# Kernel optimization log

Measured on AMD Instinct MI355X. Metric: run time of the kernel, lower is better.

The kernel has to match this reference:

```python
"""One layer of a Hymba-style hybrid decoder trunk with parallel head groups.

Per layer i:
  hn   = RMSNorm(h)
  proj = hn @ w_in[i]  -> columns split into [q | k | v | z | xBC | dt]
  head group A: causal sliding-window (128) grouped-query attention with rotary q/k
                and learned per-head attention sinks, computed in banded 128-blocks
  head group B: Mamba-2 SSD mixer (causal depthwise conv on xBC, grouped B/C,
                chunked scan, D skip, SiLU(z) gate + gated RMSNorm)
  h = h + concat([A, B]) @ w_o[i]
  h = h + ConvGLU(RMSNorm(h))   (up-proj -> causal depthwise conv width 3 -> SiLU gate -> down-proj)
  h = h + sigmoid(h @ Wg + bg) * (p[i] @ Wp)   (per-layer input embedding)
out = RMSNorm(h)

Inputs: x (BATCH, SEQ, D_MODEL) f32, p (DEPTH, BATCH, SEQ, PLE_DIM) f32,
positions (BATCH, SEQ) int32, per-layer parameters stacked over DEPTH.
Output: (BATCH, SEQ, D_MODEL).
"""
import math
import jax
import jax.numpy as jnp
from jax import lax

D_MODEL = 4096
BATCH = 1
SEQ = 16384
DEPTH = 1

PLE_DIM = 256
D_MIX = D_MODEL
D_ATTN = D_MIX // 2
D_SSM = D_MIX - D_ATTN
HEAD_DIM = 64
N_Q_HEADS = D_ATTN // HEAD_DIM
N_KV_HEADS = N_Q_HEADS // 8
Q_PER_KV = N_Q_HEADS // N_KV_HEADS
WINDOW = 128
ROPE_THETA = 10000.0
SSM_HEAD_DIM = 64
N_SSM_HEADS = D_SSM // SSM_HEAD_DIM
SSM_STATE = 128
SSM_GROUPS = 8
HEADS_PER_GROUP = N_SSM_HEADS // SSM_GROUPS
SSM_CONV = 4
CHUNK = 128
D_FF = ((8 * D_MODEL // 3 + 255) // 256) * 256
FFN_CONV = 3
EPS = 1e-6

Q_COLS = N_Q_HEADS * HEAD_DIM
KV_COLS = N_KV_HEADS * HEAD_DIM
XBC_COLS = D_SSM + 2 * SSM_GROUPS * SSM_STATE
D_IN_PROJ = Q_COLS + 2 * KV_COLS + D_SSM + XBC_COLS + N_SSM_HEADS
SPLITS = [Q_COLS, Q_COLS + KV_COLS, Q_COLS + 2 * KV_COLS, Q_COLS + 2 * KV_COLS + D_SSM,
          Q_COLS + 2 * KV_COLS + D_SSM + XBC_COLS]


def rms_norm(x, g):
    xf = x.astype(jnp.float32)
    y = xf * lax.rsqrt(jnp.mean(xf * xf, axis=-1, keepdims=True) + EPS)
    return (y * g.astype(jnp.float32)).astype(x.dtype)


def causal_dwconv(x, w, b):
    K = w.shape[0]
    S = x.shape[1]
    xp = jnp.pad(x, ((0, 0), (K - 1, 0), (0, 0)))
    w = w.astype(x.dtype)
    y = xp[:, 0:S] * w[0]
    for k in range(1, K):
        y = y + xp[:, k:k + S] * w[k]
    return y + b.astype(x.dtype)


def rope(x, positions):
    half = x.shape[-1] // 2
    inv_freq = ROPE_THETA ** (-jnp.arange(half, dtype=jnp.float32) / half)
    ang = positions.astype(jnp.float32)[..., None] * inv_freq
    cos = jnp.cos(ang)[:, :, None, :]
    sin = jnp.sin(ang)[:, :, None, :]
    xf = x.astype(jnp.float32)
    x1, x2 = xf[..., :half], xf[..., half:]
    return jnp.concatenate([x1 * cos - x2 * sin, x2 * cos + x1 * sin], axis=-1).astype(x.dtype)


def sliding_window_attention(q, k, v, sinks):
    B, S = q.shape[0], q.shape[1]
    nb = S // WINDOW
    qb = q.reshape(B, nb, WINDOW, N_KV_HEADS, Q_PER_KV, HEAD_DIM)

    def band(t):
        tp = jnp.pad(t, ((0, 0), (WINDOW, 0), (0, 0), (0, 0)))
        tp = tp.reshape(B, nb + 1, WINDOW, N_KV_HEADS, HEAD_DIM)
        return jnp.concatenate([tp[:, :-1], tp[:, 1:]], axis=2)

    kb, vb = band(k), band(v)
    scores = jnp.einsum('bnqkgd,bnskd->bnkgqs', qb, kb,
                        preferred_element_type=jnp.float32) * (HEAD_DIM ** -0.5)
    qi = jnp.arange(WINDOW)[:, None]
    si = jnp.arange(2 * WINDOW)[None, :]
    diff = qi + WINDOW - si
    in_band = (diff >= 0) & (diff < WINDOW)
    key_pos = (jnp.arange(nb)[:, None] - 1) * WINDOW + jnp.arange(2 * WINDOW)[None, :]
    valid = in_band[None] & (key_pos >= 0)[:, None, :]
    scores = jnp.where(valid[None, :, None, None], scores, -jnp.inf)
    sink = jnp.broadcast_to(
        sinks.astype(jnp.float32).reshape(1, 1, N_KV_HEADS, Q_PER_KV, 1, 1),
        scores.shape[:-1] + (1,))
    probs = jax.nn.softmax(jnp.concatenate([scores, sink], axis=-1), axis=-1)[..., :-1]
    out = jnp.einsum('bnkgqs,bnskd->bnqkgd', probs.astype(v.dtype), vb)
    return out.reshape(B, S, N_Q_HEADS * HEAD_DIM)


def ssd_mixer(z, xbc, dt, conv_w, conv_b, dt_bias, a_log, d_skip, norm_g):
    B, S = z.shape[0], z.shape[1]
    f32 = jnp.float32
    G, R, P, N, L = SSM_GROUPS, HEADS_PER_GROUP, SSM_HEAD_DIM, SSM_STATE, CHUNK
    nc = S // L
    xbc = jax.nn.silu(causal_dwconv(xbc, conv_w, conv_b)).astype(f32)
    xs = xbc[..., :D_SSM]
    bm = xbc[..., D_SSM:D_SSM + G * N]
    cm = xbc[..., D_SSM + G * N:]
    dt = jax.nn.softplus(dt.astype(f32) + dt_bias.astype(f32))
    a = -jnp.exp(a_log.astype(f32)).reshape(G, R)
    x = xs.reshape(B, nc, L, G, R, P)
    dtc = dt.reshape(B, nc, L, G, R)
    xdt = x * dtc[..., None]
    bmat = bm.reshape(B, nc, L, G, N)
    cmat = cm.reshape(B, nc, L, G, N)
    a_cs = jnp.cumsum(jnp.moveaxis(dtc * a, 2, -1), axis=-1)
    li = jnp.arange(L)
    causal = li[:, None] >= li[None, :]
    seg = a_cs[..., :, None] - a_cs[..., None, :]
    decay = jnp.exp(jnp.where(causal, seg, -jnp.inf))
    cb = jnp.einsum('bclgn,bcsgn->bcgls', cmat, bmat)
    w_intra = cb[:, :, :, None] * decay
    y_diag = jnp.einsum('bcgrls,bcsgrp->bclgrp', w_intra, xdt)
    decay_to_end = jnp.moveaxis(jnp.exp(a_cs[..., -1:] - a_cs), -1, 2)
    chunk_states = jnp.einsum('bclgn,bclgrp->bcgrpn', bmat, xdt * decay_to_end[..., None])
    chunk_decay = jnp.exp(a_cs[..., -1])

    def step(state, inp):
        s_c, d_c = inp
        return state * d_c[..., None, None] + s_c, state

    init = jnp.zeros((B, G, R, P, N), f32)
    _, prev = lax.scan(step, init, (jnp.moveaxis(chunk_states, 1, 0), jnp.moveaxis(chunk_decay, 1, 0)))
    prev = jnp.moveaxis(prev, 0, 1)
    decay_in = jnp.moveaxis(jnp.exp(a_cs), -1, 2)[..., None]
    y_off = jnp.einsum('bclgn,bcgrpn->bclgrp', cmat, prev) * decay_in
    y = y_diag + y_off + x * d_skip.astype(f32).reshape(G, R)[:, :, None]
    y = y.reshape(B, S, D_SSM) * jax.nn.silu(z.astype(f32))
    return rms_norm(y, norm_g).astype(z.dtype)


def conv_glu_ffn(h, w_up, conv_w, conv_b, w_down):
    u = causal_dwconv(h @ w_up, conv_w, conv_b)
    gate, up = u[..., :D_FF], u[..., D_FF:]
    return (jax.nn.silu(gate) * up) @ w_down


def setup_inputs(seed: int = 0) -> dict:
    key = jax.random.key(seed)
    ks = jax.random.split(key, 24)
    f32 = jnp.float32

    def nrm(k, shape, scale):
        return jax.random.normal(k, shape, f32) * scale

    x = nrm(ks[0], (BATCH, SEQ, D_MODEL), 1.0)
    p = nrm(ks[1], (DEPTH, BATCH, SEQ, PLE_DIM), 1.0)
    positions = jnp.broadcast_to(jnp.arange(SEQ, dtype=jnp.int32), (BATCH, SEQ))
    norm_mix_g = 1.0 + nrm(ks[2], (DEPTH, D_MODEL), 0.02)
    w_in = nrm(ks[3], (DEPTH, D_MODEL, D_IN_PROJ), D_MODEL ** -0.5)
    attn_sinks = nrm(ks[4], (DEPTH, N_Q_HEADS), 0.5)
    ssm_conv_w = nrm(ks[5], (DEPTH, SSM_CONV, XBC_COLS), SSM_CONV ** -0.5)
    ssm_conv_b = nrm(ks[6], (DEPTH, XBC_COLS), 0.02)
    dt0 = jnp.exp(jax.random.uniform(ks[7], (DEPTH, N_SSM_HEADS), f32,
                                     math.log(1e-3), math.log(1e-1)))
    ssm_dt_bias = dt0 + jnp.log(-jnp.expm1(-dt0))
    ssm_a_log = jnp.log(jax.random.uniform(ks[8], (DEPTH, N_SSM_HEADS), f32, 1.0, 16.0))
    ssm_d = 1.0 + nrm(ks[9], (DEPTH, N_SSM_HEADS), 0.1)
    ssm_norm_g = 1.0 + nrm(ks[10], (DEPTH, D_SSM), 0.02)
    w_o = nrm(ks[11], (DEPTH, D_MIX, D_MODEL), D_MIX ** -0.5)
    norm_ffn_g = 1.0 + nrm(ks[12], (DEPTH, D_MODEL), 0.02)
    w_up = nrm(ks[13], (DEPTH, D_MODEL, 2 * D_FF), D_MODEL ** -0.5)
    ffn_conv_w = nrm(ks[14], (DEPTH, FFN_CONV, 2 * D_FF), FFN_CONV ** -0.5)
    ffn_conv_b = nrm(ks[15], (DEPTH, 2 * D_FF), 0.02)
    w_down = nrm(ks[16], (DEPTH, D_FF, D_MODEL), D_FF ** -0.5)
    ple_gate_w = nrm(ks[17], (DEPTH, D_MODEL, D_MODEL), D_MODEL ** -0.5)
    ple_gate_b = nrm(ks[18], (DEPTH, D_MODEL), 0.01)
    ple_proj = nrm(ks[19], (DEPTH, PLE_DIM, D_MODEL), PLE_DIM ** -0.5)
    norm_final_g = 1.0 + nrm(ks[20], (D_MODEL,), 0.02)
    return {'x': x, 'p': p, 'positions': positions, 'norm_mix_g': norm_mix_g, 'w_in': w_in,
            'attn_sinks': attn_sinks, 'ssm_conv_w': ssm_conv_w, 'ssm_conv_b': ssm_conv_b,
            'ssm_dt_bias': ssm_dt_bias, 'ssm_a_log': ssm_a_log, 'ssm_d': ssm_d,
            'ssm_norm_g': ssm_norm_g, 'w_o': w_o, 'norm_ffn_g': norm_ffn_g, 'w_up': w_up,
            'ffn_conv_w': ffn_conv_w, 'ffn_conv_b': ffn_conv_b, 'w_down': w_down,
            'ple_gate_w': ple_gate_w, 'ple_gate_b': ple_gate_b, 'ple_proj': ple_proj,
            'norm_final_g': norm_final_g}


def reference(x, p, positions, norm_mix_g, w_in, attn_sinks, ssm_conv_w, ssm_conv_b,
              ssm_dt_bias, ssm_a_log, ssm_d, ssm_norm_g, w_o, norm_ffn_g, w_up,
              ffn_conv_w, ffn_conv_b, w_down, ple_gate_w, ple_gate_b, ple_proj,
              norm_final_g):
    B, S = x.shape[0], x.shape[1]
    h = x
    for i in range(DEPTH):
        hn = rms_norm(h, norm_mix_g[i])
        proj = hn @ w_in[i]
        q, k, v, z, xbc, dt = jnp.split(proj, SPLITS, axis=-1)
        q = rope(q.reshape(B, S, N_Q_HEADS, HEAD_DIM), positions)
        k = rope(k.reshape(B, S, N_KV_HEADS, HEAD_DIM), positions)
        v = v.reshape(B, S, N_KV_HEADS, HEAD_DIM)
        y_attn = sliding_window_attention(q, k, v, attn_sinks[i])
        y_ssm = ssd_mixer(z, xbc, dt, ssm_conv_w[i], ssm_conv_b[i], ssm_dt_bias[i],
                          ssm_a_log[i], ssm_d[i], ssm_norm_g[i])
        h = h + jnp.concatenate([y_attn, y_ssm], axis=-1) @ w_o[i]
        h = h + conv_glu_ffn(rms_norm(h, norm_ffn_g[i]), w_up[i], ffn_conv_w[i],
                             ffn_conv_b[i], w_down[i])
        gate = jax.nn.sigmoid((h @ ple_gate_w[i] + ple_gate_b[i]).astype(jnp.float32)).astype(h.dtype)
        h = h + gate * (p[i] @ ple_proj[i])
    return rms_norm(h, norm_final_g)
```

## Files before the change

### kernel.hip

```cpp
#include <hip/hip_runtime.h>
#include <cstdio>
#include <cstdint>
#include <cstring>
namespace pg8 {
#define PG8_LAS __attribute__((address_space(3)))
typedef unsigned short bf16_t;
typedef short bf16x8 __attribute__((ext_vector_type(8)));
typedef float f32x4 __attribute__((ext_vector_type(4)));
typedef unsigned u32x4 __attribute__((ext_vector_type(4)));
typedef int i32x4 __attribute__((ext_vector_type(4)));
constexpr int BM = 256, BK = 64, HALF = 128, HTB = HALF * BK * 2  , STAGE_BYTES = 8 * HTB, NXCD = 8, WGM = 8;

__host__ __device__ __forceinline__ int lds_byte(int r, int c) { const int st = (r >> 4) * 2 + (c >> 5), rr = r & 15, cc = c & 31, ob = rr * 64 + cc * 2; return st * 1024 + (ob ^ (((ob >> 9) & 1) << 5)); }
__host__ __device__ __forceinline__ void stage_rc(int b, int& R, int& C) { const int st = b / 1024, sb = b % 1024, swz = sb ^ (((sb >> 9) & 1) << 5); R = (st >> 1) * 16 + swz / 64; C = (st & 1) * 32 + (swz % 64) / 2; }
__host__ __device__ __forceinline__ int perm32(int rho) { const int n = rho >> 4, i = rho & 15; return 8 * (i >> 2) + 4 * n + (i & 3); }

struct Unit { int pm, pn; };
struct Gemm { const bf16_t* A; const bf16_t* Bt; int M, N, K; size_t a_tstep = 0; };

struct StaticOrder {
    int nM, nN, nwg, G, c;
    __host__ __device__ void init(int M, int N, int G_, int c_) { nM = M / BM; nN = N / BM; nwg = nM * nN; G = G_; c = c_; }
    __host__ __device__ bool next(int i, Unit& u) const {
        const long L = (long)i * G + c; if (L >= nwg) return false;
// ... 634 lines not shown
        if (qd == 0) unsafeAtomicAdd(rss + trow, ss);
    }
    __syncthreads();
}
constexpr int ATT_K = 0, ATT_V = 32768;
__device__ __forceinline__ unsigned off64(unsigned row, unsigned ch) { return 128u * row + 16u * (ch ^ (row & 7)); }
__device__ __forceinline__ s16x4 lds_tr4_64(LAS const unsigned char* tile, unsigned rowbase, unsigned c32, unsigned lane) {
    const unsigned blk = (lane >> 4) & 1, q = (lane & 15) >> 2, p = lane & 3;
    LAS const unsigned char* a = tile + off64(rowbase + q, 4 * c32 + 2 * blk + (p >> 1)) + 8 * (p & 1);
    return __builtin_bit_cast(s16x4, __builtin_amdgcn_ds_read_tr16_b64_v4i16((LAS s16x4*)a));
}
__device__ __forceinline__ void attn_unit(LAS unsigned char* lds, const bf16_t* Q, const bf16_t* Kb, const bf16_t* V, const float* sinks, bf16_t* MIX, int nb, int kv, int tid, int lane, int wave) {
    const int hq = kv * 8 + wave, h = lane >> 5, l31 = lane & 31;
    bf16x8 Qf[4];
#pragma unroll
    for (int ks = 0; ks < 4; ++ks) Qf[ks] = *(const bf16x8*)(Q + (size_t)(128 * nb + l31) * 2048 + hq * 64 + 16 * ks + 8 * h);
#pragma unroll
    for (int j = 0; j < 4; ++j) { const int idx = tid + 512 * j, row = idx >> 3, ch = idx & 7; int tok = 128 * (nb - 1) + row; tok = tok < 0 ? 0 : tok;
        const size_t go = (size_t)tok * 256 + kv * 64 + ch * 8;
        *(LAS u32x4*)(lds + ATT_K + off64(row, ch)) = *(const u32x4*)(Kb + go);
        *(LAS u32x4*)(lds + ATT_V + off64(row, ch)) = *(const u32x4*)(V + go); }
    __syncthreads();
    const float sink = sinks[hq];
    LAS const unsigned char* kt_ = lds + ATT_K; LAS const unsigned char* vt_ = lds + ATT_V;
    for (int sb = 0; sb < 4; ++sb) {
        const size_t qrow = (size_t)(128 * nb + 32 * sb + l31);
        f32x16 S[5];
#pragma unroll
        for (int rel = 0; rel < 5; ++rel) {
#pragma unroll
            for (int e = 0; e < 16; ++e) S[rel][e] = 0.f;
#pragma unroll
            for (int ks = 0; ks < 4; ++ks) { const bf16x8 Kf = *(LAS const bf16x8*)(kt_ + off64(32 * (sb + rel) + l31, 2 * ks + h)); S[rel] = MFMA32(Kf, Qf[ks], S[rel]); }
        }
        if (sb < 3) {
#pragma unroll
            for (int ks = 0; ks < 4; ++ks) Qf[ks] = *(const bf16x8*)(Q + (qrow + 32) * 2048 + hq * 64 + 16 * ks + 8 * h); }
        float m = -1e30f;
#pragma unroll
        for (int rel = 0; rel < 5; ++rel) { const bool tile_ok = (nb > 0) || (sb + rel >= 4);
#pragma unroll
            for (int i = 0; i < 16; ++i) { const int kr = (i & 3) + 8 * (i >> 2) + 4 * h; bool ok = tile_ok;
                if (rel == 0) ok = ok && (kr > l31);
                if (rel == 4) ok = ok && (kr <= l31);
                const float s = ok ? S[rel][i] * 0.125f : -1e30f; S[rel][i] = s; m = fmaxf(m, s); } }
        m = fmaxf(m, __shfl_xor(m, 32)); m = fmaxf(m, sink);
        float lsum = 0.f;
#pragma unroll
        for (int rel = 0; rel < 5; ++rel)
#pragma unroll
            for (int i = 0; i < 16; ++i) { const float p = __expf(S[rel][i] - m); S[rel][i] = p; lsum += p; }
        lsum += __shfl_xor(lsum, 32); lsum += __expf(sink - m);
        f32x16 O[2];
#pragma unroll
        for (int dt = 0; dt < 2; ++dt)
#pragma unroll
            for (int e = 0; e < 16; ++e) O[dt][e] = 0.f;
#pragma unroll
        for (int rel = 0; rel < 5; ++rel)
#pragma unroll
            for (int kp = 0; kp < 2; ++kp) { u32x4 pk; pk.x = cvt_pk_bf16(S[rel][8 * kp + 0], S[rel][8 * kp + 1]); pk.y = cvt_pk_bf16(S[rel][8 * kp + 2], S[rel][8 * kp + 3]);
                pk.z = cvt_pk_bf16(S[rel][8 * kp + 4], S[rel][8 * kp + 5]); pk.w = cvt_pk_bf16(S[rel][8 * kp + 6], S[rel][8 * kp + 7]);
                const bf16x8 Pf = __builtin_bit_cast(bf16x8, pk); const int rowb = 32 * (sb + rel) + 16 * kp + 4 * h;
#pragma unroll
                for (int dt = 0; dt < 2; ++dt) { const bf16x8 Vf = cat4(lds_tr4_64(vt_, rowb, dt, lane), lds_tr4_64(vt_, rowb + 8, dt, lane)); O[dt] = MFMA32(Vf, Pf, O[dt]); } }
        const float inv = 1.f / lsum;
        bf16_t* op = MIX + qrow * DM + 2048 + hq * 64;
#pragma unroll
        for (int dt = 0; dt < 2; ++dt)
#pragma unroll
            for (int i4 = 0; i4 < 4; ++i4) { f32x4 v; v[0] = O[dt][4 * i4] * inv; v[1] = O[dt][4 * i4 + 1] * inv; v[2] = O[dt][4 * i4 + 2] * inv; v[3] = O[dt][4 * i4 + 3] * inv;
                *(u32x2*)(op + 32 * dt + 8 * i4 + 4 * h) = pack4(v); }
    }
    __syncthreads();
}
typedef int i32x4 __attribute__((ext_vector_type(4)));
__device__ __forceinline__ f32x4 acc_i2f(const f32x4 a) { return __builtin_convertvector(__builtin_bit_cast(i32x4, a), f32x4); }
__device__ __forceinline__ u32x2 pack8_i8(const f32x4 a, const f32x4 b) {
    u32x2 w; w.x = (unsigned)((int)a[0] & 255) | ((unsigned)((int)a[1] & 255) << 8) | ((unsigned)((int)a[2] & 255) << 16) | ((unsigned)(int)a[3] << 24);
    w.y = (unsigned)((int)b[0] & 255) | ((unsigned)((int)b[1] & 255) << 8) | ((unsigned)((int)b[2] & 255) << 16) | ((unsigned)(int)b[3] << 24); return w; }
struct EpiInProj {
    static constexpr bool I8 = false, APERM = false, PERM = false, AFTER_DRAIN = false, HAS_MID = false; int tmid;
    bf16_t *Q, *Kb, *V, *Z, *XBC; float* DT; const float *rs0, *cosT, *sinT, *dt_bias;
    __device__ __forceinline__ void mid(f32x4 (&)[2][2][4][2], const pg8::Unit&, int, int) const {}
    __device__ __forceinline__ void operator()(const f32x4 (&acc)[2][2][4][2], const pg8::Unit& u, int wr, int wc, int fr, int fq) const {
        const int row0 = u.pm * 256 + wr * 64 + fr, pn = u.pn;
        if (pn < 9) {
            bf16_t* base = pn < 8 ? Q : Kb; const int ld = pn < 8 ? 2048 : 256, hb = pn < 8 ? pn * 4 : 0, dlo = 16 * (wc & 1) + 4 * fq;
#pragma unroll
            for (int ai = 0; ai < 2; ++ai) {
                float sv[4]; f32x4 cv[4], sn[4];
#pragma unroll
                for (int m = 0; m < 4; ++m) { const int row = row0 + ai * 128 + m * 16; sv[m] = rs0[row];
                    cv[m] = *(const f32x4*)(cosT + (size_t)row * 32 + dlo); sn[m] = *(const f32x4*)(sinT + (size_t)row * 32 + dlo); }
                asm volatile("" ::: "memory");
#pragma unroll
                for (int m = 0; m < 4; ++m) { const int row = row0 + ai * 128 + m * 16; const float s = sv[m]; const f32x4 c4 = cv[m], s4 = sn[m];
#pragma unroll
                    for (int bj = 0; bj < 2; ++bj) { const int hh = hb + 2 * bj + (wc >> 1); const f32x4 x1 = acc[ai][bj][m][0], x2 = acc[ai][bj][m][1];
                        const f32x4 o1 = (x1 * c4 - x2 * s4) * s, o2 = (x2 * c4 + x1 * s4) * s;
                        bf16_t* dst = base + (size_t)row * ld + hh * 64 + dlo;
                        *(u32x2*)dst = pack4(o1); *(u32x2*)(dst + 32) = pack4(o2); } }
                asm volatile("" ::: "memory"); }
        } else if (pn < 34) {
            bf16_t* base; int ld, col0;
            if (pn == 9) { base = V; ld = 256; col0 = 0; } else if (pn < 18) { base = Z; ld = 2048; col0 = (pn - 10) * 256; } else { base = XBC; ld = 4096; col0 = (pn - 18) * 256; }
            col0 += wc * 32 + 8 * fq;
            float sv[2][4];
#pragma unroll
            for (int ai = 0; ai < 2; ++ai)
#pragma unroll
                for (int m = 0; m < 4; ++m) sv[ai][m] = rs0[row0 + ai * 128 + m * 16];
            asm volatile("" ::: "memory");
#pragma unroll
            for (int ai = 0; ai < 2; ++ai)
#pragma unroll
                for (int m = 0; m < 4; ++m) { const int row = row0 + ai * 128 + m * 16; const float s = sv[ai][m];
#pragma unroll
                    for (int bj = 0; bj < 2; ++bj) *(u32x4*)(base + (size_t)row * ld + col0 + bj * 128) = pack8(acc[ai][bj][m][0] * s, acc[ai][bj][m][1] * s); }
        } else if (wc == 0) {
            const f32x4 b0 = *(const f32x4*)(dt_bias + 8 * fq), b1 = *(const f32x4*)(dt_bias + 8 * fq + 4);
            float sv[2][4];
#pragma unroll
            for (int ai = 0; ai < 2; ++ai)
#pragma unroll
                for (int m = 0; m < 4; ++m) sv[ai][m] = rs0[row0 + ai * 128 + m * 16];
            asm volatile("" ::: "memory");
#pragma unroll
            for (int ai = 0; ai < 2; ++ai)
#pragma unroll
                for (int m = 0; m < 4; ++m) { const int row = row0 + ai * 128 + m * 16; const float s = sv[ai][m];
                    f32x4 v0 = acc[ai][0][m][0] * s + b0, v1 = acc[ai][0][m][1] * s + b1;
#pragma unroll
                    for (int e = 0; e < 4; ++e) { v0[e] = softplus_f(v0[e]); v1[e] = softplus_f(v1[e]); }
                    *(f32x4*)(DT + (size_t)row * 32 + 8 * fq) = v0; *(f32x4*)(DT + (size_t)row * 32 + 8 * fq + 4) = v1; }
        }
    }
};
struct EpiWo {
    static constexpr bool I8 = false, APERM = false, PERM = false, AFTER_DRAIN = false, HAS_MID = true; int tmid;
    const float* x; bf16_t* HB; const float* rss_ssm; float* rss1; signed char* HQ; const float* rs0;
    __device__ __forceinline__ void mid(f32x4 (&acc)[2][2][4][2], const pg8::Unit& u, int wr, int fr) const {
#pragma unroll
        for (int ai = 0; ai < 2; ++ai)
#pragma unroll
            for (int m = 0; m < 4; ++m) { const int row = u.pm * 256 + wr * 64 + fr + ai * 128 + m * 16; const float sc = rsqrtf(rss_ssm[row] * (1.f / DSSM) + EPS);
#pragma unroll
                for (int bj = 0; bj < 2; ++bj)
#pragma unroll
                    for (int n = 0; n < 2; ++n) acc[ai][bj][m][n] *= sc; }
    }
    __device__ __forceinline__ void operator()(const f32x4 (&acc)[2][2][4][2], const pg8::Unit& u, int wr, int wc, int fr, int fq) const {
        const int row0 = u.pm * 256 + wr * 64 + fr, col0 = u.pn * 256 + wc * 32 + 8 * fq;
#pragma unroll
        for (int ai = 0; ai < 2; ++ai)
#pragma unroll
            for (int mp = 0; mp < 2; ++mp) {
                f32x4 xr[2][2][2]; float iqv[2];
#pragma unroll
                for (int mm = 0; mm < 2; ++mm) { const int row = row0 + ai * 128 + (2 * mp + mm) * 16; iqv[mm] = rs0[row];
#pragma unroll
                    for (int bj = 0; bj < 2; ++bj) { const size_t off = (size_t)row * DM + col0 + bj * 128; xr[mm][bj][0] = *(const f32x4*)(x + off); xr[mm][bj][1] = *(const f32x4*)(x + off + 4); } }
#pragma unroll
                for (int mm = 0; mm < 2; ++mm) { const int m = 2 * mp + mm, row = row0 + ai * 128 + m * 16; float ss = 0.f; const float iq = (127.f / QCLIP) * iqv[mm];
#pragma unroll
                    for (int bj = 0; bj < 2; ++bj) { const size_t off = (size_t)row * DM + col0 + bj * 128;
                        const f32x4 h0 = xr[mm][bj][0] + acc[ai][bj][m][0], h1 = xr[mm][bj][1] + acc[ai][bj][m][1];
                        *(u32x4*)(HB + off) = pack8(h0, h1);
                        { f32x4 q0, q1;
#pragma unroll
                          for (int ee = 0; ee < 4; ++ee) { q0[ee] = fminf(fmaxf(rintf(h0[ee] * iq), -127.f), 127.f); q1[ee] = fminf(fmaxf(rintf(h1[ee] * iq), -127.f), 127.f); }
                          *(u32x2*)(HQ + off) = pack8_i8(q0, q1); }
                        ss += (h0[0] * h0[0] + h0[1] * h0[1]) + (h0[2] * h0[2] + h0[3] * h0[3]) + (h1[0] * h1[0] + h1[1] * h1[1]) + (h1[2] * h1[2] + h1[3] * h1[3]); }
                    ss += __shfl_xor(ss, 16); ss += __shfl_xor(ss, 32);
                    if (fq == 0) unsafeAtomicAdd(rss1 + row, ss); }
                asm volatile("" ::: "memory"); }
    }
};
struct EpiUpPlain {
    static constexpr bool I8 = false, APERM = false, PERM = false, AFTER_DRAIN = false, HAS_MID = false; int tmid;
    bf16_t* U; const float* rss1;
    __device__ __forceinline__ void mid(f32x4 (&)[2][2][4][2], const pg8::Unit&, int, int) const {}
    __device__ __forceinline__ void operator()(const f32x4 (&acc)[2][2][4][2], const pg8::Unit& u, int wr, int wc, int fr, int fq) const {
        const int row0 = u.pm * 256 + wr * 64 + fr, col0 = u.pn * 256 + wc * 32 + 8 * fq;
#pragma unroll
        for (int ai = 0; ai < 2; ++ai)
#pragma unroll
            for (int m = 0; m < 4; ++m) { const int row = row0 + ai * 128 + m * 16; const float s = rsqrtf(rss1[row] * (1.f / DM) + EPS);
#pragma unroll
                for (int bj = 0; bj < 2; ++bj) *(u32x4*)(U + (size_t)row * DFF + col0 + bj * 128) = pack8(acc[ai][bj][m][0] * s, acc[ai][bj][m][1] * s); }
    }
};
struct EpiDown {
    static constexpr bool I8 = false, APERM = false, PERM = false, AFTER_DRAIN = false, HAS_MID = false; int tmid;
    bf16_t* HB; signed char* HQ; const float* rss1;
    __device__ __forceinline__ void mid(f32x4 (&)[2][2][4][2], const pg8::Unit&, int, int) const {}
    __device__ __forceinline__ void operator()(const f32x4 (&acc)[2][2][4][2], const pg8::Unit& u, int wr, int wc, int fr, int fq) const {
        const int row0 = u.pm * 256 + wr * 64 + fr, col0 = u.pn * 256 + wc * 32 + 8 * fq;
#pragma unroll
        for (int ai = 0; ai < 2; ++ai) {
            u32x4 hr[4][2]; float q1v[4];
#pragma unroll
            for (int m = 0; m < 4; ++m) { q1v[m] = rss1[row0 + ai * 128 + m * 16];
#pragma unroll
                for (int bj = 0; bj < 2; ++bj) hr[m][bj] = *(const u32x4*)(HB + (size_t)(row0 + ai * 128 + m * 16) * DM + col0 + bj * 128); }
#pragma unroll
            for (int m = 0; m < 4; ++m) { const float iq = (127.f / QCLIP) * rsqrtf(q1v[m] * (1.f / DM) + EPS);
#pragma unroll
                for (int bj = 0; bj < 2; ++bj) { float hv[8]; unpack8(hr[m][bj], hv); const size_t off = (size_t)(row0 + ai * 128 + m * 16) * DM + col0 + bj * 128;
                    f32x4 h0 = acc[ai][bj][m][0], h1 = acc[ai][bj][m][1];
#pragma unroll
                    for (int e = 0; e < 4; ++e) { h0[e] += hv[e]; h1[e] += hv[4 + e]; }
                    *(u32x4*)(HB + off) = pack8(h0, h1);
                    f32x4 q0, q1;
#pragma unroll
                    for (int ee = 0; ee < 4; ++ee) { q0[ee] = fminf(fmaxf(rintf(h0[ee] * iq), -127.f), 127.f); q1[ee] = fminf(fmaxf(rintf(h1[ee] * iq), -127.f), 127.f); }
                    *(u32x2*)(HQ + off) = pack8_i8(q0, q1); } }
            asm volatile("" ::: "memory"); }
    }
};
struct EpiBf {
    static constexpr bool I8 = false, APERM = false, PERM = false, AFTER_DRAIN = false, HAS_MID = false; int tmid;
    bf16_t* O; int ldo;
    __device__ __forceinline__ void mid(f32x4 (&)[2][2][4][2], const pg8::Unit&, int, int) const {}
    __device__ __forceinline__ void operator()(const f32x4 (&acc)[2][2][4][2], const pg8::Unit& u, int wr, int wc, int fr, int fq) const {
        const int row0 = u.pm * 256 + wr * 64 + fr, col0 = u.pn * 256 + wc * 32 + 8 * fq;
#pragma unroll
        for (int ai = 0; ai < 2; ++ai)
#pragma unroll
            for (int m = 0; m < 4; ++m) { const int row = row0 + ai * 128 + m * 16;
#pragma unroll
                for (int bj = 0; bj < 2; ++bj) *(u32x4*)(O + (size_t)row * ldo + col0 + bj * 128) = pack8(acc[ai][bj][m][0], acc[ai][bj][m][1]); }
    }
};
struct EpiGate {
    static constexpr bool I8 = true, APERM = false, PERM = false, AFTER_DRAIN = false, HAS_MID = false; int tmid;
    float* H; const bf16_t* HB; const bf16_t* PP; const float* bg; float* rss3; const float* rss1; const float* cmax;
    __device__ __forceinline__ void mid(f32x4 (&)[2][2][4][2], const pg8::Unit&, int, int) const {}
    __device__ __forceinline__ void operator()(const f32x4 (&acc)[2][2][4][2], const pg8::Unit& u, int wr, int wc, int fr, int fq) const {
        const int row0 = u.pm * 256 + wr * 64 + fr, col0 = u.pn * 256 + wc * 32 + 8 * fq;
        f32x4 bv[2][2], sb[2][2];
#pragma unroll
        for (int bj = 0; bj < 2; ++bj) { bv[bj][0] = *(const f32x4*)(bg + col0 + bj * 128); bv[bj][1] = *(const f32x4*)(bg + col0 + bj * 128 + 4);
            sb[bj][0] = *(const f32x4*)(cmax + col0 + bj * 128) * (1.f / 127.f); sb[bj][1] = *(const f32x4*)(cmax + col0 + bj * 128 + 4) * (1.f / 127.f); }
#pragma unroll
        for (int ai = 0; ai < 2; ++ai)
#pragma unroll
            for (int mp = 0; mp < 2; ++mp) {
                u32x4 hr[2][2], pr[2][2]; float q1v[2];
#pragma unroll
                for (int mm = 0; mm < 2; ++mm) { const int row = row0 + ai * 128 + (2 * mp + mm) * 16; q1v[mm] = rss1[row];
#pragma unroll
                    for (int bj = 0; bj < 2; ++bj) { const size_t off = (size_t)row * DM + col0 + bj * 128; hr[mm][bj] = *(const u32x4*)(HB + off); pr[mm][bj] = *(const u32x4*)(PP + off); } }
#pragma unroll
                for (int mm = 0; mm < 2; ++mm) { const int m = 2 * mp + mm, row = row0 + ai * 128 + m * 16; float ss = 0.f; const float sa = (QCLIP / 127.f) * sqrtf(q1v[mm] * (1.f / DM) + EPS);
#pragma unroll
                    for (int bj = 0; bj < 2; ++bj) { const size_t off = (size_t)row * DM + col0 + bj * 128;
                        float pv[8], hv[8]; unpack8(pr[mm][bj], pv); unpack8(hr[mm][bj], hv);
                        const f32x4 g0 = acc_i2f(acc[ai][bj][m][0]) * (sb[bj][0] * sa) + bv[bj][0], g1 = acc_i2f(acc[ai][bj][m][1]) * (sb[bj][1] * sa) + bv[bj][1]; f32x4 h0, h1;
#pragma unroll
                        for (int e = 0; e < 4; ++e) { h0[e] = hv[e] + pv[e] * sigm_f(g0[e]); h1[e] = hv[4 + e] + pv[4 + e] * sigm_f(g1[e]); }
                        *(f32x4*)(H + off) = h0; *(f32x4*)(H + off + 4) = h1;
                        ss += (h0[0] * h0[0] + h0[1] * h0[1]) + (h0[2] * h0[2] + h0[3] * h0[3]) + (h1[0] * h1[0] + h1[1] * h1[1]) + (h1[2] * h1[2] + h1[3] * h1[3]); }
                    ss += __shfl_xor(ss, 16); ss += __shfl_xor(ss, 32);
                    if (fq == 0) unsafeAtomicAdd(rss3 + row, ss); }
                asm volatile("" ::: "memory"); }
    }
};


__device__ __forceinline__ float dpp_shr1z(float src) { return __int_as_float(__builtin_amdgcn_update_dpp(0, __float_as_int(src), 0x111, 0xf, 0xf, true)); }
__device__ __forceinline__ f32x4 shr1z4(const f32x4 a) { f32x4 r; r[0] = dpp_shr1z(a[0]); r[1] = dpp_shr1z(a[1]); r[2] = dpp_shr1z(a[2]); r[3] = dpp_shr1z(a[3]); return r; }
struct EpiUpConv {
    static constexpr bool I8 = true, APERM = true, PERM = false, AFTER_DRAIN = false, HAS_MID = false; int tmid;
    bf16_t* ACT; const float* rss1; const float* cw; const float* cb; LAS float* X; const float* rs0; const float* cmax;
    __device__ __forceinline__ void mid(f32x4 (&)[2][2][4][2], const pg8::Unit&, int, int) const {}
    __device__ __forceinline__ void conv4(f32x4 (&y)[4], const f32x4 (&x)[4], LAS const float* wl) const {
        const f32x4 w0 = *(LAS const f32x4*)wl, w1 = *(LAS const f32x4*)(wl + 128), w2 = *(LAS const f32x4*)(wl + 256), b = *(LAS const f32x4*)(wl + 384);
        const f32x4 x1 = shr1z4(x[3]), x2 = shr1z4(x[2]);
        y[0] = b + w2 * x[0] + w1 * x1 + w0 * x2;
        y[1] = b + w2 * x[1] + w1 * x[0] + w0 * x1;
        y[2] = b + w2 * x[2] + w1 * x[1] + w0 * x[0];
        y[3] = b + w2 * x[3] + w1 * x[2] + w0 * x[1];
    }
    __device__ __forceinline__ void operator()(const f32x4 (&acc)[2][2][4][2], const pg8::Unit& u, int wr, int wc, int fr, int fq) const {
        const int T0 = 254 * u.pm - 2, colp = wc * 32 + 8 * fq, cbase = u.pn * 128 + colp;
        LAS float* WL = X + 2048;
        typedef float f32x2 __attribute__((ext_vector_type(2)));
        const int tid = (wr * 4 + wc) * 64 + fq * 16 + fr, q = tid >> 6, c2 = (tid & 63) * 2, gu = q >> 2, k = q & 3;
        const float* src = (k < 3 ? cw + (size_t)k * 2 * DFF : cb) + gu * DFF + u.pn * 128 + c2;
        f32x2 wv = *(const f32x2*)src;
        const f32x2 cm = *(const f32x2*)(cmax + gu * DFF + u.pn * 128 + c2);
        float qv[2][4], r0v[2][4];
#pragma unroll
        for (int ai = 0; ai < 2; ++ai)
#pragma unroll
            for (int m = 0; m < 4; ++m) { const int t = T0 + ai * 128 + wr * 64 + 4 * fr + m; const int tc = ((t >= 0) && (t < SEQ)) ? t : 0; qv[ai][m] = rss1[tc]; r0v[ai][m] = rs0[tc]; }
        asm volatile("" ::: "memory");
        if (k < 3) wv = wv * cm * (1.f / 127.f);
        *(LAS f32x2*)(WL + q * 128 + c2) = wv;
        float rs[2][4];
#pragma unroll
        for (int ai = 0; ai < 2; ++ai)
#pragma unroll
            for (int m = 0; m < 4; ++m) { const int t = T0 + ai * 128 + wr * 64 + 4 * fr + m; const bool ok = (t >= 0) && (t < SEQ);
                rs[ai][m] = ok ? rsqrtf(qv[ai][m] * (1.f / DM) + EPS) * (QCLIP / 127.f) * __builtin_amdgcn_rcpf(r0v[ai][m]) : 0.f; }
        if (fr == 15) {
#pragma unroll
            for (int ai = 0; ai < 2; ++ai)
#pragma unroll
                for (int bj = 0; bj < 2; ++bj)
#pragma unroll
                    for (int n = 0; n < 2; ++n) { *(LAS f32x4*)(X + ((2 * ai + wr) * 2 + 0) * 256 + bj * 128 + colp + 4 * n) = acc_i2f(acc[ai][bj][2][n]) * rs[ai][2];
                                                  *(LAS f32x4*)(X + ((2 * ai + wr) * 2 + 1) * 256 + bj * 128 + colp + 4 * n) = acc_i2f(acc[ai][bj][3][n]) * rs[ai][3]; }
        }
        asm volatile("s_waitcnt lgkmcnt(0)" ::: "memory"); __builtin_amdgcn_s_barrier(); asm volatile("" ::: "memory");
#pragma unroll
        for (int ai = 0; ai < 2; ++ai) {
            const int pb = 2 * ai + wr - 1;
#pragma unroll
            for (int n = 0; n < 2; ++n) {
                const int cl = colp + 4 * n, cch = cbase + 4 * n;
                asm volatile("" ::: "memory");
                f32x4 yg[4], yu[4];
                { f32x4 x[4];
#pragma unroll
                  for (int m = 0; m < 4; ++m) x[m] = acc_i2f(acc[ai][0][m][n]) * rs[ai][m];
                  conv4(yg, x, WL + cl); }
                asm volatile("" : "+v"(yg[0]), "+v"(yg[1]), "+v"(yg[2]), "+v"(yg[3]) :: "memory");
                { f32x4 x[4];
#pragma unroll
                  for (int m = 0; m < 4; ++m) x[m] = acc_i2f(acc[ai][1][m][n]) * rs[ai][m];
                  conv4(yu, x, WL + 512 + cl); }
                if (fr == 0 && pb >= 0) {
                    const f32x4 h1g = *(LAS const f32x4*)(X + (pb * 2 + 1) * 256 + cl), h2g = *(LAS const f32x4*)(X + (pb * 2) * 256 + cl);
                    const f32x4 h1u = *(LAS const f32x4*)(X + (pb * 2 + 1) * 256 + 128 + cl), h2u = *(LAS const f32x4*)(X + (pb * 2) * 256 + 128 + cl);
                    const f32x4 g0 = *(LAS const f32x4*)(WL + cl), g1 = *(LAS const f32x4*)(WL + 128 + cl), u0 = *(LAS const f32x4*)(WL + 512 + cl), u1 = *(LAS const f32x4*)(WL + 640 + cl);
                    yg[0] += g1 * h1g + g0 * h2g; yg[1] += g0 * h1g; yu[0] += u1 * h1u + u0 * h2u; yu[1] += u0 * h1u;
                }
#pragma unroll
                for (int m = 0; m < 4; ++m) { const int R = ai * 128 + wr * 64 + 4 * fr + m, t = T0 + R; f32x4 o;
#pragma unroll
                    for (int e = 0; e < 4; ++e) o[e] = silu_f(yg[m][e]) * yu[m][e];
                    if (R >= 2 && t < SEQ) *(u32x2*)(ACT + (size_t)t * DFF + cch) = pack4(o); }
            }
        }
    }
};
constexpr int LDS_BYTES = 147456;
constexpr int RING_BYTES = 131072, MISC_OFF = RING_BYTES + 320;
constexpr int N_PHASES = 10;
struct Args { const float* in[22]; float* out; unsigned char* ws; int ph_lo, ph_hi, li, pad; };
struct PpOrder {
    int c, G;
    __device__ __forceinline__ bool next(int i, pg8::Unit& u) const {
        int L;
        if (G == 256) { if (c < 192) { if (i >= 2) return false; L = c * 2 + i; } else { if (i >= 10) return false; L = 384 + (c - 192) * 10 + i; } }
        else { L = i * G + c; if (L >= 1024) return false; }
        u.pm = L >> 4; u.pn = L & 15; return true;
    }
    __device__ __forceinline__ void a_ready(const pg8::Unit&) const {}
    __device__ __forceinline__ void done(const pg8::Unit&) const {}
};
typedef const __attribute__((address_space(4))) Args* ArgsP;
__device__ __forceinline__ ArgsP fresh_args() { ArgsP p = (ArgsP)__builtin_amdgcn_kernarg_segment_ptr(); asm volatile("" : "+s"(p)); return p; }
__device__ __forceinline__ int fresh_tid() { int t = threadIdx.x; asm volatile("" : "+v"(t)); return t; }
#define PH_IDS() ArgsP ap = fresh_args(); unsigned char* ws = ap->ws; float* ctl = (float*)(ws + WS_CTL); const int tid = fresh_tid(), lane = tid & 63, wave = __builtin_amdgcn_readfirstlane(tid >> 6); \
    const int G = gridDim.x, c = blockIdx.x, gw = c * 8 + wave, NGW = G * 8; const size_t gt = (size_t)c * 512 + tid, NGT = (size_t)G * 512; \
    (void)ctl; (void)lane; (void)gw; (void)NGW; (void)gt; (void)NGT; (void)ws
__global__ void __launch_bounds__(512, 2) k_fwd(Args a_unused) {
    extern __shared__ __attribute__((aligned(16))) unsigned char lds_raw[];
    LAS unsigned char* lds = (LAS unsigned char*)lds_raw;
    int lo, hi;
    XcdBarrier bar;
    {   PH_IDS();
        volatile LAS unsigned* MISC = (volatile LAS unsigned*)(lds + MISC_OFF);
        for (int u = tid; u < (LDS_BYTES - RING_BYTES) / 4; u += 512) ((LAS unsigned*)(lds + RING_BYTES))[u] = 0u;
        __syncthreads();
        bar = xcd_barrier_post((unsigned*)ctl + CW_BAR + ap->li * XCD_BAR_WORDS, MISC + 8);
        lo = ap->ph_lo; hi = ap->ph_hi; }
#define IN(k) (lo <= (k) && (k) < hi)
#define SEAM(k) do { if (IN(k) && IN((k) + 1)) xcd_barrier(bar); } while (0)

    if (IN(0)) { PH_IDS();
        LAS unsigned* scr = (LAS unsigned*)(lds + wave * 16384);
        TrJob j; j.pad = 0; j.qmax = nullptr;
        j.W = ap->in[4]; j.WT = (bf16_t*)(ws + WS_WIN); j.kscale = ap->in[3]; j.K = DM; j.N = NPROJ; j.nrows = NPROJ_PAD; j.kind = 1; j.kxor = 0; j.kscale_n = DM; ph_transpose(j, scr, gw, NGW, lane);
        j.kscale = nullptr; j.K = DM; j.N = DM; j.nrows = DM; j.kind = 0; j.kxor = 0; j.kscale_n = 0;
        j.W = ap->in[20]; j.WT = (bf16_t*)(ws + WS_WP); j.K = PLE; ph_transpose(j, scr, gw, NGW, lane);
        ph_xprep(ap->in[0], (bf16_t*)(ws + WS_XB), (float*)(ws + WS_RS0), gw, NGW, lane);
        ph_pprep(ap->in[1], (bf16_t*)(ws + WS_PB), gt, NGT);
        ph_trig((const int*)ap->in[2], (float*)(ws + WS_COS), (float*)(ws + WS_SIN), gt, NGT);
    }
    SEAM(0);
    if (IN(1)) { PH_IDS();
        { pg8::Gemm g{(const bf16_t*)(ws + WS_XB), (const bf16_t*)(ws + WS_WIN), SEQ, NPROJ_PAD, DM}; pg8::StaticOrder S; S.init(SEQ, NPROJ_PAD, G, c);
          EpiInProj E{0, (bf16_t*)(ws + WS_Q), (bf16_t*)(ws + WS_K), (bf16_t*)(ws + WS_V), (bf16_t*)(ws + WS_Z), (bf16_t*)(ws + WS_XBC), (float*)(ws + WS_DT),
                      (const float*)(ws + WS_RS0), (const float*)(ws + WS_COS), (const float*)(ws + WS_SIN), ap->in[8]};
          pg8::gemm_phase<EpiInProj, pg8::StaticOrder, true, true>(lds, g, S, E); }
        { pg8::Gemm g{(const bf16_t*)(ws + WS_PB), (const bf16_t*)(ws + WS_WP), SEQ, DM, PLE}; PpOrder S{c, G};
          EpiBf E{0, (bf16_t*)(ws + WS_PP), DM};
          pg8::gemm_phase<EpiBf, PpOrder, true, true>(lds, g, S, E); }
    }
    SEAM(1);
    if (IN(2)) { PH_IDS();
        for (int u = c; u < 512; u += G) attn_unit(lds, (const bf16_t*)(ws + WS_Q), (const bf16_t*)(ws + WS_K), (const bf16_t*)(ws + WS_V), ap->in[5], (bf16_t*)(ws + WS_MIX), u >> 2, u & 3, tid, lane, wave);
        for (int u = c; u < 1024; u += G) { const int ch = u >> 3, g = u & 7;
            ssd_stage<false>(lds, (const bf16_t*)(ws + WS_XBC), ap->in[6], ap->in[7], (const float*)(ws + WS_DT), ap->in[9], ch, g, tid, lane, wave);
            ssd_pass1_unit(lds, (float*)(ws + WS_STATES), (float*)(ws + WS_CDEC), ch, g, lane, wave);
            __syncthreads(); }
    }
    if (IN(2)) { PH_IDS();
        ph_colmax(ap->in[14], ap->in[13], DM, 2 * DFF, (unsigned*)ctl + CW_CMAX_UP, gw, NGW, lane);
        ph_colmax(ap->in[18], nullptr, DM, DM, (unsigned*)ctl + CW_CMAX_G, gw, NGW, lane);
    }
    SEAM(2);
    if (IN(3)) { PH_IDS(); ssd_scan((const float*)(ws + WS_STATES), (const float*)(ws + WS_CDEC), (bf16_t*)(ws + WS_PREV), gt, NGT); }
    SEAM(3);
    if (IN(4)) {
        for (int s = 0; s < 3; ++s) {
            const bool copy_first = ((blockIdx.x >> 3) & 1) != 0;
            if (s == 1) { PH_IDS();
                for (int u = c; u < 1024; u += G) { const int ch = u >> 3, g = u & 7;
                    ssd_stage<true>(lds, (const bf16_t*)(ws + WS_XBC), ap->in[6], ap->in[7], (const float*)(ws + WS_DT), ap->in[9], ch, g, tid, lane, wave);
                    ssd_pass3_unit(lds, (const bf16_t*)(ws + WS_PREV), ap->in[10], (const bf16_t*)(ws + WS_Z), (bf16_t*)(ws + WS_MIX), ctl + CW_RSS_SSM, ch, g, tid, lane, wave); }
            } else if ((s == 0) == copy_first) { PH_IDS();
                LAS unsigned* scr = (LAS unsigned*)(lds + wave * 16384);
                TrJob j; j.pad = 0; j.qmax = nullptr;
                j.W = ap->in[12]; j.WT = (bf16_t*)(ws + WS_WO); j.kscale = ap->in[11]; j.K = DM; j.N = DM; j.nrows = DM; j.kind = 0; j.kxor = 2048; j.kscale_n = 2048; ph_transpose(j, scr, gw, NGW, lane);
                j.qmax = ctl + CW_CMAX_UP; j.W = ap->in[14]; j.WT = (bf16_t*)(ws + WS_WUP); j.kscale = ap->in[13]; j.K = DM; j.N = 2 * DFF; j.nrows = 2 * DFF; j.kind = 2; j.kxor = 0; j.kscale_n = DM; ph_transpose_q8(j, scr, gw, NGW, lane); j.qmax = nullptr;
                j.W = ap->in[17]; j.WT = (bf16_t*)(ws + WS_WDN); j.kscale = nullptr; j.K = DFF; j.N = DM; j.nrows = DM; j.kind = 0; j.kxor = 0; j.kscale_n = 0; ph_transpose(j, scr, gw, NGW, lane);
                j.qmax = ctl + CW_CMAX_G; j.W = ap->in[18]; j.WT = (bf16_t*)(ws + WS_WG); j.K = DM; ph_transpose_q8(j, scr, gw, NGW, lane); j.qmax = nullptr;
                __syncthreads();
            }
        }
    }
    SEAM(4);
    if (IN(5)) { PH_IDS();
        pg8::Gemm g{(const bf16_t*)(ws + WS_MIX), (const bf16_t*)(ws + WS_WO), SEQ, DM, DM}; pg8::StaticOrder S; S.init(SEQ, DM, G, c);
        EpiWo E{32, ap->in[0], (bf16_t*)(ws + WS_XB), ctl + CW_RSS_SSM, ctl + CW_RSS1, (signed char*)(ws + WS_H1Q), (const float*)(ws + WS_RS0)};
        pg8::gemm_phase<EpiWo, pg8::StaticOrder, true, true>(lds, g, S, E);
    }
    SEAM(5);
    if (IN(6)) { PH_IDS();
        pg8::Gemm g{(const bf16_t*)(ws + WS_H1Q - 2 * DM), (const bf16_t*)(ws + WS_WUP), 65 * 256, 2 * DFF, DM, (size_t)254 * DM};     pg8::StaticOrder S; S.init(65 * 256, 2 * DFF, G, c);
        EpiUpConv E{0, (bf16_t*)(ws + WS_ACT), ctl + CW_RSS1, ap->in[15], ap->in[16], (LAS float*)(lds + RING_BYTES + 1024), (const float*)(ws + WS_RS0), ctl + CW_CMAX_UP};
        pg8::gemm_phase<EpiUpConv, pg8::StaticOrder, true, true>(lds, g, S, E);
    }
    SEAM(6);
    if (IN(7)) { PH_IDS();
        pg8::Gemm g{(const bf16_t*)(ws + WS_ACT), (const bf16_t*)(ws + WS_WDN), SEQ, DM, DFF}; pg8::StaticOrder S; S.init(SEQ, DM, G, c);
        EpiDown E{0, (bf16_t*)(ws + WS_XB), (signed char*)(ws + WS_H2Q), ctl + CW_RSS1};
        pg8::gemm_phase<EpiDown, pg8::StaticOrder, true, true>(lds, g, S, E);
    }
    SEAM(7);
    if (IN(8)) { PH_IDS();
        pg8::Gemm g{(const bf16_t*)(ws + WS_H2Q), (const bf16_t*)(ws + WS_WG), SEQ, DM, DM}; pg8::StaticOrder S; S.init(SEQ, DM, G, c);
        EpiGate E{0, ap->out, (const bf16_t*)(ws + WS_XB), (const bf16_t*)(ws + WS_PP), ap->in[19], ctl + CW_RSS3, ctl + CW_RSS1, ctl + CW_CMAX_G};
        pg8::gemm_phase<EpiGate, pg8::StaticOrder, true, true>(lds, g, S, E);
    }
    SEAM(8);
    if (IN(9)) { PH_IDS(); ph_final_norm(ap->out, ctl + CW_RSS3, ap->in[21], gt, NGT); }
#undef IN
#undef SEAM
}

#ifndef MK_N_LAUNCHES
#define MK_N_LAUNCHES 1
#endif
extern "C" void kernel_launch(void* const* d_in, const int* in_sizes, int n_in, void* d_out, int out_size, void* d_ws, size_t ws_size, hipStream_t stream) {
    if (n_in != 22 || out_size != SEQ * DM || ws_size < WS_END) { fprintf(stderr, "kernel_launch: unexpected shapes (n_in %d out %d ws %zu)\n", n_in, out_size, ws_size); return; }
    unsigned char* ws = (unsigned char*)d_ws;
    static int grid = 0;
    if (grid == 0) {
        int dev = 0, cus = 0, per_cu = 0;
        (void)hipGetDevice(&dev); (void)hipDeviceGetAttribute(&cus, hipDeviceAttributeMultiprocessorCount, dev);
        (void)hipFuncSetAttribute((const void*)k_fwd, hipFuncAttributeMaxDynamicSharedMemorySize, LDS_BYTES);
        (void)hipOccupancyMaxActiveBlocksPerMultiprocessor(&per_cu, (const void*)k_fwd, 512, LDS_BYTES);
        if (per_cu < 1) fprintf(stderr, "kernel_launch: occupancy query says %d blocks per CU\n", per_cu);
        (void)hipGetLastError();
        grid = cus > 0 ? cus : 256;
    }
    (void)hipMemsetAsync(ws + WS_CTL, 0, CTL_ZERO_BYTES, stream);
    Args a; memset(&a, 0, sizeof(a)); for (int i = 0; i < 22; ++i) a.in[i] = (const float*)d_in[i]; a.out = (float*)d_out; a.ws = ws;
    if (MK_N_LAUNCHES == 1) { a.ph_lo = 0; a.ph_hi = N_PHASES; a.li = 0; hipLaunchKernelGGL(k_fwd, dim3(grid), dim3(512), LDS_BYTES, stream, a); }
    else for (int k = 0; k < N_PHASES; ++k) { a.ph_lo = k; a.ph_hi = k + 1; a.li = k; hipLaunchKernelGGL(k_fwd, dim3(grid), dim3(512), LDS_BYTES, stream, a); }
}
```

Baseline: 5.182 ms.

## Software-pipeline epilogue loads and move weight transposes into scan phase

Result: no change. 5.176 ms (-0.1%).

```diff
diff --git a/kernel.hip b/kernel.hip
--- a/kernel.hip
+++ b/kernel.hip
@@ -810,31 +810,31 @@
     }
     __device__ __forceinline__ void operator()(const f32x4 (&acc)[2][2][4][2], const pg8::Unit& u, int wr, int wc, int fr, int fq) const {
         const int row0 = u.pm * 256 + wr * 64 + fr, col0 = u.pn * 256 + wc * 32 + 8 * fq;
-#pragma unroll
-        for (int ai = 0; ai < 2; ++ai)
-#pragma unroll
-            for (int mp = 0; mp < 2; ++mp) {
-                f32x4 xr[2][2][2]; float iqv[2];
-#pragma unroll
-                for (int mm = 0; mm < 2; ++mm) { const int row = row0 + ai * 128 + (2 * mp + mm) * 16; iqv[mm] = rs0[row];
-#pragma unroll
-                    for (int bj = 0; bj < 2; ++bj) { const size_t off = (size_t)row * DM + col0 + bj * 128; xr[mm][bj][0] = *(const f32x4*)(x + off); xr[mm][bj][1] = *(const f32x4*)(x + off + 4); } }
-#pragma unroll
-                for (int mm = 0; mm < 2; ++mm) { const int m = 2 * mp + mm, row = row0 + ai * 128 + m * 16; float ss = 0.f; const float iq = (127.f / QCLIP) * iqv[mm];
-#pragma unroll
-                    for (int bj = 0; bj < 2; ++bj) { const size_t off = (size_t)row * DM + col0 + bj * 128;
-                        const f32x4 h0 = xr[mm][bj][0] + acc[ai][bj][m][0], h1 = xr[mm][bj][1] + acc[ai][bj][m][1];
-                        *(u32x4*)(HB + off) = pack8(h0, h1);
-                        { f32x4 q0, q1;
-#pragma unroll
-                          for (int ee = 0; ee < 4; ++ee) { q0[ee] = fminf(fmaxf(rintf(h0[ee] * iq), -127.f), 127.f); q1[ee] = fminf(fmaxf(rintf(h1[ee] * iq), -127.f), 127.f); }
-                          *(u32x2*)(HQ + off) = pack8_i8(q0, q1); }
-                        ss += (h0[0] * h0[0] + h0[1] * h0[1]) + (h0[2] * h0[2] + h0[3] * h0[3]) + (h1[0] * h1[0] + h1[1] * h1[1]) + (h1[2] * h1[2] + h1[3] * h1[3]); }
-                    ss += __shfl_xor(ss, 16); ss += __shfl_xor(ss, 32);
-                    if (fq == 0) unsafeAtomicAdd(rss1 + row, ss); }
+        f32x4 xr[2][2][2][2]; float iqv[2][2];
+#define WO_LOAD(b) do { _Pragma("unroll") for (int mm = 0; mm < 2; ++mm) { const int row = row0 + ((b) >> 1) * 128 + (2 * ((b) & 1) + mm) * 16; iqv[(b) & 1][mm] = rs0[row]; \
+            _Pragma("unroll") for (int bj = 0; bj < 2; ++bj) { const size_t off = (size_t)row * DM + col0 + bj * 128; xr[(b) & 1][mm][bj][0] = *(const f32x4*)(x + off); xr[(b) & 1][mm][bj][1] = *(const f32x4*)(x + off + 4); } } } while (0)
+        WO_LOAD(0);
+#pragma unroll
+        for (int b = 0; b < 4; ++b) { const int ai = b >> 1, mp = b & 1;
+            if (b < 3) WO_LOAD(b + 1);
+            asm volatile("" ::: "memory");
+#pragma unroll
+            for (int mm = 0; mm < 2; ++mm) { const int m = 2 * mp + mm, row = row0 + ai * 128 + m * 16; float ss = 0.f; const float iq = (127.f / QCLIP) * iqv[b & 1][mm];
+#pragma unroll
+                for (int bj = 0; bj < 2; ++bj) { const size_t off = (size_t)row * DM + col0 + bj * 128;
+                    const f32x4 h0 = xr[b & 1][mm][bj][0] + acc[ai][bj][m][0], h1 = xr[b & 1][mm][bj][1] + acc[ai][bj][m][1];
+                    *(u32x4*)(HB + off) = pack8(h0, h1);
+                    { f32x4 q0, q1;
+#pragma unroll
+                      for (int ee = 0; ee < 4; ++ee) { q0[ee] = fminf(fmaxf(rintf(h0[ee] * iq), -127.f), 127.f); q1[ee] = fminf(fmaxf(rintf(h1[ee] * iq), -127.f), 127.f); }
+                      *(u32x2*)(HQ + off) = pack8_i8(q0, q1); }
+                    ss += (h0[0] * h0[0] + h0[1] * h0[1]) + (h0[2] * h0[2] + h0[3] * h0[3]) + (h1[0] * h1[0] + h1[1] * h1[1]) + (h1[2] * h1[2] + h1[3] * h1[3]); }
+                ss += __shfl_xor(ss, 16); ss += __shfl_xor(ss, 32);
+                if (fq == 0) unsafeAtomicAdd(rss1 + row, ss); }
                 asm volatile("" ::: "memory"); }
     }
 };
+#undef WO_LOAD
 struct EpiUpPlain {
     static constexpr bool I8 = false, APERM = false, PERM = false, AFTER_DRAIN = false, HAS_MID = false; int tmid;
     bf16_t* U; const float* rss1;
@@ -901,27 +901,25 @@
 #pragma unroll
         for (int bj = 0; bj < 2; ++bj) { bv[bj][0] = *(const f32x4*)(bg + col0 + bj * 128); bv[bj][1] = *(const f32x4*)(bg + col0 + bj * 128 + 4);
             sb[bj][0] = *(const f32x4*)(cmax + col0 + bj * 128) * (1.f / 127.f); sb[bj][1] = *(const f32x4*)(cmax + col0 + bj * 128 + 4) * (1.f / 127.f); }
-#pragma unroll
-        for (int ai = 0; ai < 2; ++ai)
-#pragma unroll
-            for (int mp = 0; mp < 2; ++mp) {
-                u32x4 hr[2][2], pr[2][2]; float q1v[2];
-#pragma unroll
-                for (int mm = 0; mm < 2; ++mm) { const int row = row0 + ai * 128 + (2 * mp + mm) * 16; q1v[mm] = rss1[row];
-#pragma unroll
-                    for (int bj = 0; bj < 2; ++bj) { const size_t off = (size_t)row * DM + col0 + bj * 128; hr[mm][bj] = *(const u32x4*)(HB + off); pr[mm][bj] = *(const u32x4*)(PP + off); } }
-#pragma unroll
-                for (int mm = 0; mm < 2; ++mm) { const int m = 2 * mp + mm, row = row0 + ai * 128 + m * 16; float ss = 0.f; const float sa = (QCLIP / 127.f) * sqrtf(q1v[mm] * (1.f / DM) + EPS);
-#pragma unroll
-                    for (int bj = 0; bj < 2; ++bj) { const size_t off = (size_t)row * DM + col0 + bj * 128;
-                        float pv[8], hv[8]; unpack8(pr[mm][bj], pv); unpack8(hr[mm][bj], hv);
-                        const f32x4 g0 = acc_i2f(acc[ai][bj][m][0]) * (sb[bj][0] * sa) + bv[bj][0], g1 = acc_i2f(acc[ai][bj][m][1]) * (sb[bj][1] * sa) + bv[bj][1]; f32x4 h0, h1;
-#pragma unroll
-                        for (int e = 0; e < 4; ++e) { h0[e] = hv[e] + pv[e] * sigm_f(g0[e]); h1[e] = hv[4 + e] + pv[4 + e] * sigm_f(g1[e]); }
-                        *(f32x4*)(H + off) = h0; *(f32x4*)(H + off + 4) = h1;
-                        ss += (h0[0] * h0[0] + h0[1] * h0[1]) + (h0[2] * h0[2] + h0[3] * h0[3]) + (h1[0] * h1[0] + h1[1] * h1[1]) + (h1[2] * h1[2] + h1[3] * h1[3]); }
-                    ss += __shfl_xor(ss, 16); ss += __shfl_xor(ss, 32);
-                    if (fq == 0) unsafeAtomicAdd(rss3 + row, ss); }
+        u32x4 hr[2][2], pr[2][2]; float q1v[2];
+#define GT_LOAD(b) do { const int row_ = row0 + ((b) >> 2) * 128 + ((b) & 3) * 16; q1v[(b) & 1] = rss1[row_]; \
+            _Pragma("unroll") for (int bj = 0; bj < 2; ++bj) { const size_t off = (size_t)row_ * DM + col0 + bj * 128; hr[(b) & 1][bj] = *(const u32x4*)(HB + off); pr[(b) & 1][bj] = *(const u32x4*)(PP + off); } } while (0)
+        GT_LOAD(0);
+#pragma unroll
+        for (int b = 0; b < 8; ++b) { const int ai = b >> 2, m = b & 3, row = row0 + ai * 128 + m * 16;
+            if (b < 7) GT_LOAD(b + 1);
+            asm volatile("" ::: "memory");
+            float ss = 0.f; const float sa = (QCLIP / 127.f) * sqrtf(q1v[b & 1] * (1.f / DM) + EPS);
+#pragma unroll
+            for (int bj = 0; bj < 2; ++bj) { const size_t off = (size_t)row * DM + col0 + bj * 128;
+                float pv[8], hv[8]; unpack8(pr[b & 1][bj], pv); unpack8(hr[b & 1][bj], hv);
+                const f32x4 g0 = acc_i2f(acc[ai][bj][m][0]) * (sb[bj][0] * sa) + bv[bj][0], g1 = acc_i2f(acc[ai][bj][m][1]) * (sb[bj][1] * sa) + bv[bj][1]; f32x4 h0, h1;
+#pragma unroll
+                for (int e = 0; e < 4; ++e) { h0[e] = hv[e] + pv[e] * sigm_f(g0[e]); h1[e] = hv[4 + e] + pv[4 + e] * sigm_f(g1[e]); }
+                *(f32x4*)(H + off) = h0; *(f32x4*)(H + off + 4) = h1;
+                ss += (h0[0] * h0[0] + h0[1] * h0[1]) + (h0[2] * h0[2] + h0[3] * h0[3]) + (h1[0] * h1[0] + h1[1] * h1[1]) + (h1[2] * h1[2] + h1[3] * h1[3]); }
+            ss += __shfl_xor(ss, 16); ss += __shfl_xor(ss, 32);
+            if (fq == 0) unsafeAtomicAdd(rss3 + row, ss);
                 asm volatile("" ::: "memory"); }
     }
 };
@@ -1073,25 +1071,19 @@
         ph_colmax(ap->in[18], nullptr, DM, DM, (unsigned*)ctl + CW_CMAX_G, gw, NGW, lane);
     }
     SEAM(2);
-    if (IN(3)) { PH_IDS(); ssd_scan((const float*)(ws + WS_STATES), (const float*)(ws + WS_CDEC), (bf16_t*)(ws + WS_PREV), gt, NGT); }
+    if (IN(3)) { PH_IDS(); ssd_scan((const float*)(ws + WS_STATES), (const float*)(ws + WS_CDEC), (bf16_t*)(ws + WS_PREV), gt, NGT);
+        LAS unsigned* scr = (LAS unsigned*)(lds + wave * 16384);
+        TrJob j; j.pad = 0; j.qmax = nullptr;
+        j.W = ap->in[12]; j.WT = (bf16_t*)(ws + WS_WO); j.kscale = ap->in[11]; j.K = DM; j.N = DM; j.nrows = DM; j.kind = 0; j.kxor = 2048; j.kscale_n = 2048; ph_transpose(j, scr, gw, NGW, lane);
+        j.qmax = ctl + CW_CMAX_UP; j.W = ap->in[14]; j.WT = (bf16_t*)(ws + WS_WUP); j.kscale = ap->in[13]; j.K = DM; j.N = 2 * DFF; j.nrows = 2 * DFF; j.kind = 2; j.kxor = 0; j.kscale_n = DM; ph_transpose_q8(j, scr, gw, NGW, lane); j.qmax = nullptr;
+        j.W = ap->in[17]; j.WT = (bf16_t*)(ws + WS_WDN); j.kscale = nullptr; j.K = DFF; j.N = DM; j.nrows = DM; j.kind = 0; j.kxor = 0; j.kscale_n = 0; ph_transpose(j, scr, gw, NGW, lane);
+        j.qmax = ctl + CW_CMAX_G; j.W = ap->in[18]; j.WT = (bf16_t*)(ws + WS_WG); j.K = DM; ph_transpose_q8(j, scr, gw, NGW, lane); j.qmax = nullptr;
+    }
     SEAM(3);
-    if (IN(4)) {
-        for (int s = 0; s < 3; ++s) {
-            const bool copy_first = ((blockIdx.x >> 3) & 1) != 0;
-            if (s == 1) { PH_IDS();
-                for (int u = c; u < 1024; u += G) { const int ch = u >> 3, g = u & 7;
-                    ssd_stage<true>(lds, (const bf16_t*)(ws + WS_XBC), ap->in[6], ap->in[7], (const float*)(ws + WS_DT), ap->in[9], ch, g, tid, lane, wave);
-                    ssd_pass3_unit(lds, (const bf16_t*)(ws + WS_PREV), ap->in[10], (const bf16_t*)(ws + WS_Z), (bf16_t*)(ws + WS_MIX), ctl + CW_RSS_SSM, ch, g, tid, lane, wave); }
-            } else if ((s == 0) == copy_first) { PH_IDS();
-                LAS unsigned* scr = (LAS unsigned*)(lds + wave * 16384);
-                TrJob j; j.pad = 0; j.qmax = nullptr;
-                j.W = ap->in[12]; j.WT = (bf16_t*)(ws + WS_WO); j.kscale = ap->in[11]; j.K = DM; j.N = DM; j.nrows = DM; j.kind = 0; j.kxor = 2048; j.kscale_n = 2048; ph_transpose(j, scr, gw, NGW, lane);
-                j.qmax = ctl + CW_CMAX_UP; j.W = ap->in[14]; j.WT = (bf16_t*)(ws + WS_WUP); j.kscale = ap->in[13]; j.K = DM; j.N = 2 * DFF; j.nrows = 2 * DFF; j.kind = 2; j.kxor = 0; j.kscale_n = DM; ph_transpose_q8(j, scr, gw, NGW, lane); j.qmax = nullptr;
-                j.W = ap->in[17]; j.WT = (bf16_t*)(ws + WS_WDN); j.kscale = nullptr; j.K = DFF; j.N = DM; j.nrows = DM; j.kind = 0; j.kxor = 0; j.kscale_n = 0; ph_transpose(j, scr, gw, NGW, lane);
-                j.qmax = ctl + CW_CMAX_G; j.W = ap->in[18]; j.WT = (bf16_t*)(ws + WS_WG); j.K = DM; ph_transpose_q8(j, scr, gw, NGW, lane); j.qmax = nullptr;
-                __syncthreads();
-            }
-        }
+    if (IN(4)) { PH_IDS();
+        for (int u = c; u < 1024; u += G) { const int ch = u >> 3, g = u & 7;
+            ssd_stage<true>(lds, (const bf16_t*)(ws + WS_XBC), ap->in[6], ap->in[7], (const float*)(ws + WS_DT), ap->in[9], ch, g, tid, lane, wave);
+            ssd_pass3_unit(lds, (const bf16_t*)(ws + WS_PREV), ap->in[10], (const bf16_t*)(ws + WS_Z), (bf16_t*)(ws + WS_MIX), ctl + CW_RSS_SSM, ch, g, tid, lane, wave); }
     }
     SEAM(4);
     if (IN(5)) { PH_IDS();
```
